# Kernel tuning notes

Measured on AMD Instinct MI355X. Metric: run time of the kernel, lower is better.

The kernel has to match this reference:

```python
import math
import jax
import jax.numpy as jnp
from jax import lax

D_MODEL = 1024
BATCH = 8
SEQ = 4096
DEPTH = 2

GRID_W = 64
CTX_LEN = 256
N_EVEN = (DEPTH + 1) // 2
N_ODD = DEPTH // 2
N_MOD = 9
D_FF = 2816
NORM_EPS = 1e-6
MIX_WIDTH = D_MODEL
A_WIDTH = MIX_WIDTH // 2
A_HEADS = 4
A_QK_DIM = A_WIDTH // (2 * A_HEADS)
A_V_DIM = 2 * A_QK_DIM
B_WIDTH = MIX_WIDTH - A_WIDTH
AB_IN = 3 * A_WIDTH + 3 * B_WIDTH
HY_IN = 3 * B_WIDTH
HY_ORDER = 2
HY_SHORT = 3
HY_EMB = 33
HY_BANDS = (HY_EMB - 1) // 2
HY_FILTER_HID = 64
HY_INNER = 2
HY_FILTER_STD = 0.03
HY_TARGET = 1e-2
HY_MAX_DECAY = math.log(HY_TARGET) / 0.3
HY_MIN_DECAY = math.log(HY_TARGET) / 1.5
C_WIDTH = MIX_WIDTH
C_HEADS = 16
C_HEAD_DIM = C_WIDTH // C_HEADS
NA_ROWS_MAX = 8
NA_COLS = 16
ROPE_BASE = 10000.0
QBLOCK = 128


def rmsnorm(x, w):
    xf = x.astype(jnp.float32)
    y = xf * lax.rsqrt(jnp.mean(xf * xf, axis=-1, keepdims=True) + NORM_EPS)
    return (y * w.astype(jnp.float32)).astype(x.dtype)


def adaln_in(h, gain, mod, k):
    return rmsnorm(h, gain) * (1.0 + mod[:, 3 * k + 1]) + mod[:, 3 * k]


def swiglu(h, w1, w3, w2):
    return (jax.nn.silu(h @ w1) * (h @ w3)) @ w2


def macaron(h, gain, mod, k, w1, w3, w2):
    return h + 0.5 * mod[:, 3 * k + 2] * swiglu(adaln_in(h, gain, mod, k), w1, w3, w2)


def axial_rope(x):
    n = x.shape[1]
    t = jnp.arange(n)
    pos = (t // GRID_W, t % GRID_W)
    half = x.shape[-1] // 2
    nf = half // 2
    inv_freq = ROPE_BASE ** (-jnp.arange(nf, dtype=jnp.float32) / nf)
    bshape = (1, n) + (1,) * (x.ndim - 3) + (nf,)
    parts = []
    for a in range(2):
        ang = pos[a].astype(jnp.float32)[:, None] * inv_freq
        cos = jnp.cos(ang).reshape(bshape).astype(x.dtype)
        sin = jnp.sin(ang).reshape(bshape).astype(x.dtype)
        xa = x[..., a * half:(a + 1) * half]
        x1, x2 = xa[..., :nf], xa[..., nf:]
        parts += [x1 * cos - x2 * sin, x1 * sin + x2 * cos]
    return jnp.concatenate(parts, axis=-1)


def diff_attend(q, k, v, lam):
    s = jnp.einsum('bqhmd,bkhmd->bhmqk', q, k).astype(jnp.float32) * (A_QK_DIM ** -0.5)
    p = jax.nn.softmax(s, axis=-1)
    a = (p[:, :, 0] - lam * p[:, :, 1]).astype(v.dtype)
    return jnp.einsum('bhqk,bkhd->bqhd', a, v)


def plain_attend(q, k, v):
    s = jnp.einsum('bqhd,bkhd->bhqk', q, k).astype(jnp.float32) * (q.shape[-1] ** -0.5)
    p = jax.nn.softmax(s, axis=-1).astype(v.dtype)
    return jnp.einsum('bhqk,bkhd->bqhd', p, v)


def short_conv(u, w, b):
    n = u.shape[1]
    pad = HY_SHORT // 2
    up = jnp.pad(u, ((0, 0), (pad, pad), (0, 0)))
    return sum(up[:, j:j + n] * w[j] for j in range(HY_SHORT)) + b


def hyena_filters(n, f_w0, f_b0, f_w1, f_b1, f_freq, f_wout):
    t = jnp.linspace(0.0, 1.0, n, dtype=jnp.float32)[:, None]
    w = (2.0 * math.pi / n) * jnp.arange(n, dtype=jnp.float32)[:, None]
    bands = jnp.linspace(1e-4, HY_BANDS - 1, HY_BANDS, dtype=jnp.float32)[None, :]
    z = jnp.concatenate([t, jnp.cos(bands * w), -jnp.sin(bands * w)], axis=-1)
    hid = jnp.sin(f_freq * (z @ f_w0 + f_b0))
    for i in range(HY_INNER):
        hid = jnp.sin(f_freq * (hid @ f_w1[i] + f_b1[i]))
    filt = (hid @ f_wout).reshape(n, HY_ORDER, 2, B_WIDTH)
    deltas = jnp.abs(jnp.linspace(HY_MIN_DECAY, HY_MAX_DECAY, B_WIDTH, dtype=jnp.float32))
    window = jnp.exp(-t * deltas)
    return filt * window[:, None, None, :]


def long_conv_bidir(v, h_fwd, h_bwd, skip):
    n = v.shape[1]
    taps = jnp.concatenate([h_fwd, jnp.zeros_like(h_fwd[:1]), h_bwd[:0:-1]], axis=0)
    taps_f = jnp.fft.rfft(taps.astype(jnp.float32), n=2 * n, axis=0)
    v_f = jnp.fft.rfft(v.astype(jnp.float32), n=2 * n, axis=1)
    y = jnp.fft.irfft(v_f * taps_f[None], n=2 * n, axis=1)[:, :n]
    return (y + v.astype(jnp.float32) * skip.astype(jnp.float32)).astype(v.dtype)


def hyena(u, conv_w, conv_b, f_w0, f_b0, f_w1, f_b1, f_freq, f_wout, hy_b):
    n = u.shape[1]
    u = short_conv(u, conv_w, conv_b)
    x1, x2, v = jnp.split(u, 3, axis=-1)
    filt = hyena_filters(n, f_w0, f_b0, f_w1, f_b1, f_freq, f_wout)
    z = x1 * long_conv_bidir(v, filt[:, 0, 0], filt[:, 0, 1], hy_b[0])
    z = x2 * long_conv_bidir(z, filt[:, 1, 0], filt[:, 1, 1], hy_b[1])
    return z


def mixer_ab(h_lat, h_ctx, w_in, w_out, lam_p, subln_w, conv_w, conv_b,
             f_w0, f_b0, f_w1, f_b1, f_freq, f_wout, hy_b, layer, need_ctx):
    bsz, n, _ = h_lat.shape
    n_ctx = h_ctx.shape[1]
    lam_init = 0.8 - 0.6 * math.exp(-0.3 * layer)
    lam = (jnp.exp(jnp.sum(lam_p[0] * lam_p[1]).astype(jnp.float32))
           - jnp.exp(jnp.sum(lam_p[2] * lam_p[3]).astype(jnp.float32)) + lam_init)

    def head_out(o):
        return (rmsnorm(o, subln_w) * (1.0 - lam_init)).reshape(o.shape[0], o.shape[1], A_WIDTH)

    def hy(u):
        return hyena(u, conv_w, conv_b, f_w0, f_b0, f_w1, f_b1, f_freq, f_wout, hy_b)

    u_l = h_lat @ w_in
    q_l = axial_rope(u_l[..., :A_WIDTH].reshape(bsz, n, A_HEADS, 2, A_QK_DIM))
    k_l = axial_rope(u_l[..., A_WIDTH:2 * A_WIDTH].reshape(bsz, n, A_HEADS, 2, A_QK_DIM))
    v_l = u_l[..., 2 * A_WIDTH:3 * A_WIDTH].reshape(bsz, n, A_HEADS, A_V_DIM)
    if need_ctx:
        u_c = h_ctx @ w_in
        kv_c = u_c[..., A_WIDTH:3 * A_WIDTH]
    else:
        kv_c = h_ctx @ w_in[:, A_WIDTH:3 * A_WIDTH]
    k_c = kv_c[..., :A_WIDTH].reshape(bsz, n_ctx, A_HEADS, 2, A_QK_DIM)
    v_c = kv_c[..., A_WIDTH:].reshape(bsz, n_ctx, A_HEADS, A_V_DIM)
    k_all = jnp.concatenate([k_c, k_l], axis=1)
    v_all = jnp.concatenate([v_c, v_l], axis=1)
    nb = n // QBLOCK
    q_blk = q_l.reshape(bsz, nb, QBLOCK, A_HEADS, 2, A_QK_DIM).swapaxes(0, 1)
    o_l = lax.map(lambda qb: diff_attend(qb, k_all, v_all, lam), q_blk)
    a_l = head_out(o_l.swapaxes(0, 1).reshape(bsz, n, A_HEADS, A_V_DIM))
    b_l = hy(u_l[..., 3 * A_WIDTH:])
    y_l = jnp.concatenate([a_l, b_l], axis=-1) @ w_out
    y_c = None
    if need_ctx:
        q_c = u_c[..., :A_WIDTH].reshape(bsz, n_ctx, A_HEADS, 2, A_QK_DIM)
        a_c = head_out(diff_attend(q_c, k_c, v_c, lam))
        b_c = hy(u_c[..., 3 * A_WIDTH:])
        y_c = jnp.concatenate([a_c, b_c], axis=-1) @ w_out
    return y_l, y_c


def neighbourhood_attention(q, k, v, k_ctx, v_ctx, rpb):
    bsz, n, nh, dh = q.shape
    rows = n // GRID_W
    kr = min(NA_ROWS_MAX, rows)
    kc = NA_COLS
    scale = dh ** -0.5
    qg = q.reshape(bsz, rows, GRID_W, nh, dh)
    kg = k.reshape(bsz, rows, GRID_W, nh, dh)
    vg = v.reshape(bsz, rows, GRID_W, nh, dh)
    cols = jnp.arange(GRID_W)
    col_start = jnp.clip(cols - kc // 2, 0, GRID_W - kc)
    col_idx = col_start[:, None] + jnp.arange(kc)[None, :]
    col_off = col_idx - cols[:, None] + (NA_COLS - 1)
    rpb_cols = rpb[:, :, col_off]

    def row_step(args):
        r, q_row = args
        rs = jnp.clip(r - kr // 2, 0, rows - kr)
        k_nb = lax.dynamic_slice_in_dim(kg, rs, kr, axis=1)[:, :, col_idx]
        v_nb = lax.dynamic_slice_in_dim(vg, rs, kr, axis=1)[:, :, col_idx]
        row_off = rs + jnp.arange(kr) - r + (NA_ROWS_MAX - 1)
        bias = rpb_cols[:, row_off].transpose(0, 2, 1, 3)
        s_lat = jnp.einsum('bchd,brckhd->bhcrk', q_row, k_nb).astype(jnp.float32) * scale + bias
        s_ctx = jnp.einsum('bchd,bkhd->bhck', q_row, k_ctx).astype(jnp.float32) * scale
        s = jnp.concatenate([s_lat.reshape(bsz, nh, GRID_W, kr * kc), s_ctx], axis=-1)
        p = jax.nn.softmax(s, axis=-1).astype(v.dtype)
        p_lat = p[..., :kr * kc].reshape(bsz, nh, GRID_W, kr, kc)
        return (jnp.einsum('bhcrk,brckhd->bchd', p_lat, v_nb)
                + jnp.einsum('bhck,bkhd->bchd', p[..., kr * kc:], v_ctx))

    out = lax.map(row_step, (jnp.arange(rows), qg.swapaxes(0, 1)))
    return out.swapaxes(0, 1).reshape(bsz, n, nh * dh)


def mixer_c(h_lat, h_ctx, w_in, w_out, rpb, need_ctx):
    bsz, n, _ = h_lat.shape
    n_ctx = h_ctx.shape[1]
    u_l = (h_lat @ w_in).reshape(bsz, n, 3, C_HEADS, C_HEAD_DIM)
    if need_ctx:
        u_c = (h_ctx @ w_in).reshape(bsz, n_ctx, 3, C_HEADS, C_HEAD_DIM)
        k_c, v_c = u_c[:, :, 1], u_c[:, :, 2]
    else:
        kv_c = (h_ctx @ w_in[:, C_WIDTH:]).reshape(bsz, n_ctx, 2, C_HEADS, C_HEAD_DIM)
        k_c, v_c = kv_c[:, :, 0], kv_c[:, :, 1]
    o_l = neighbourhood_attention(u_l[:, :, 0], u_l[:, :, 1], u_l[:, :, 2], k_c, v_c, rpb)
    y_l = o_l @ w_out
    y_c = None
    if need_ctx:
        y_c = plain_attend(u_c[:, :, 0], k_c, v_c).reshape(bsz, n_ctx, C_WIDTH) @ w_out
    return y_l, y_c


def setup_inputs(seed: int = 0) -> dict:
    key = jax.random.key(seed)
    ks = jax.random.split(key, 27)
    f32 = jnp.float32
    D = D_MODEL

    def nrm(k, shape, scale):
        return jax.random.normal(k, shape, f32) * scale

    return {
        'x': nrm(ks[0], (BATCH, SEQ, D), 1.0),
        'c': nrm(ks[1], (BATCH, D), 1.0),
        'ctx': nrm(ks[2], (BATCH, CTX_LEN, D), 1.0),
        'c_ctx': nrm(ks[3], (D,), 1.0),
        'mod_w': nrm(ks[4], (DEPTH, D, N_MOD * D), 0.5 * D ** -0.5),
        'mod_b': nrm(ks[5], (DEPTH, N_MOD * D), 0.02),
        'norm_w': 1.0 + nrm(ks[6], (DEPTH, 3, D), 0.02),
        'ffn_w1': nrm(ks[7], (DEPTH, 2, D, D_FF), D ** -0.5),
        'ffn_w3': nrm(ks[8], (DEPTH, 2, D, D_FF), D ** -0.5),
        'ffn_w2': nrm(ks[9], (DEPTH, 2, D_FF, D), D_FF ** -0.5),
        'ab_w_in': nrm(ks[10], (N_EVEN, D, AB_IN), D ** -0.5),
        'ab_w_out': nrm(ks[11], (N_EVEN, MIX_WIDTH, D), MIX_WIDTH ** -0.5),
# ... rest of the reference not shown
```

## Files before the change

### kernel.hip

```cpp
#include <hip/hip_runtime.h>
#include <hip/hip_cooperative_groups.h>
#include <cstdio>
namespace cg = cooperative_groups;

#define DI __device__ __forceinline__
#define LAS __attribute__((address_space(3)))
typedef unsigned short bf16_t;
typedef short bf16x8 __attribute__((ext_vector_type(8)));
typedef float f32x4 __attribute__((ext_vector_type(4)));
typedef float f32x16 __attribute__((ext_vector_type(16)));
typedef unsigned u32x4 __attribute__((ext_vector_type(4)));
typedef unsigned u32x2 __attribute__((ext_vector_type(2)));

constexpr int D = 1024, SEQ = 4096, NB = 8, NCTX = 256, DFF = 2816;
constexpr int ML = NB * SEQ, MC = NB * NCTX, MT = ML + MC;
constexpr int NMOD = 9;
constexpr int LDS_BYTES = 131072;
constexpr int LDS_TOTAL = 163840;
constexpr int LDS_XST = LDS_TOTAL - 16;

constexpr size_t AL(size_t x) { return (x + 255) & ~(size_t)255; }
constexpr size_t WS_CTXS = 0;
constexpr size_t WS_HN   = AL(WS_CTXS + (size_t)MC * D * 4);
constexpr size_t WS_BIG  = AL(WS_HN + (size_t)MT * D * 2);
// ... 203 lines not shown
            for (int m = 0; m < 4; ++m)
#pragma unroll
                for (int bj = 0; bj < 2; ++bj) xv[m][bj] = *(const u32x4*)(xp + (size_t)m * 16 * D + bj * HALF);
#pragma unroll
            for (int m = 0; m < 4; ++m)
#pragma unroll
                for (int bj = 0; bj < 2; ++bj) {
                    const f32x4 d0 = gv[bj][0] * acc[ai][bj][m][0], d1 = gv[bj][1] * acc[ai][bj][m][1];
                    const u32x4 x = xv[m][bj]; u32x4 ov;
                    ov[0] = pk2(bflo(x[0]) + d0[0], bfhi(x[0]) + d0[1]); ov[1] = pk2(bflo(x[1]) + d0[2], bfhi(x[1]) + d0[3]);
                    ov[2] = pk2(bflo(x[2]) + d1[0], bfhi(x[2]) + d1[1]); ov[3] = pk2(bflo(x[3]) + d1[2], bfhi(x[3]) + d1[3]);
                    if (!ATOMIC) *(u32x4*)(xp + (size_t)m * 16 * D + bj * HALF) = ov;
                }
            xp += 128 * D;
        }
    }
};
typedef EpiResidT<false> EpiResid;
struct EpiRope {
    static constexpr bool PERM = false;
    bf16_t* O; const float* rope;
    DI void operator()(const f32x4 (&acc)[2][2][4][2], const Unit& u, int wr, int wc, int fr, int fq) const {
        const int rt = u.pm * BM; const bool islat = rt < ML;
        const int r0 = rt + wr * 64 + fr, cb = u.pn * BM + wc * 32 + 4 * fq, ax = wc & 1;
#pragma unroll
        for (int ai = 0; ai < 2; ++ai) {
            f32x4 csa[4], csb[4];
#pragma unroll
            for (int m = 0; m < 4; ++m) { const int row = r0 + ai * HALF + m * 16; const int t = row & 4095; const int pos = ax ? (t & 63) : (t >> 6);
                csa[m] = (f32x4){1.f, 0.f, 1.f, 0.f}; csb[m] = csa[m];
                if (islat) { csa[m] = *(const f32x4*)(rope + (pos * 16 + 4 * fq) * 2); csb[m] = *(const f32x4*)(rope + (pos * 16 + 4 * fq) * 2 + 4); } }
#pragma unroll
            for (int m = 0; m < 4; ++m) {
                const int row = r0 + ai * HALF + m * 16;
                f32x4 cs0 = csa[m], cs1 = csb[m];
                if (u.pn < 2) { cs0 *= 0.18033688011112042f; cs1 *= 0.18033688011112042f; }
#pragma unroll
                for (int bj = 0; bj < 2; ++bj) {
                    const f32x4 x1 = acc[ai][bj][m][0], x2 = acc[ai][bj][m][1];
                    const float c0 = cs0[0], s0 = cs0[1], c1 = cs0[2], s1 = cs0[3], c2 = cs1[0], s2 = cs1[1], c3 = cs1[2], s3 = cs1[3];
                    u32x2 o1, o2;
                    o1[0] = pk2(x1[0] * c0 - x2[0] * s0, x1[1] * c1 - x2[1] * s1); o1[1] = pk2(x1[2] * c2 - x2[2] * s2, x1[3] * c3 - x2[3] * s3);
                    o2[0] = pk2(x1[0] * s0 + x2[0] * c0, x1[1] * s1 + x2[1] * c1); o2[1] = pk2(x1[2] * s2 + x2[2] * c2, x1[3] * s3 + x2[3] * c3);
                    bf16_t* dst = O + (size_t)row * 1024 + cb + bj * HALF;
                    *(u32x2*)dst = o1; *(u32x2*)(dst + 16) = o2;
                }
            }
        }
    }
};
struct EpiStore {
    static constexpr bool PERM = true;
    bf16_t* O; size_t ldc; int qtiles;
    DI void operator()(const f32x4 (&acc)[2][2][4][2], const Unit& u, int wr, int wc, int fr, int fq) const {
        const int row0 = u.pm * BM + wr * 64 + fr; const size_t col0 = (size_t)u.pn * BM + wc * 32 + 8 * fq; const float qs = u.pn < qtiles ? 0.18033688011112042f : 1.f;
#pragma unroll
        for (int ai = 0; ai < 2; ++ai)
#pragma unroll
            for (int m = 0; m < 4; ++m) { bf16_t* rowp = O + (size_t)(row0 + ai * HALF + m * 16) * ldc + col0;
#pragma unroll
                for (int bj = 0; bj < 2; ++bj) { const f32x4 v0 = acc[ai][bj][m][0] * qs, v1 = acc[ai][bj][m][1] * qs; u32x4 o;
                    o[0] = pk2(v0[0], v0[1]); o[1] = pk2(v0[2], v0[3]); o[2] = pk2(v1[0], v1[1]); o[3] = pk2(v1[2], v1[3]);
                    *(u32x4*)(rowp + bj * HALF) = o; } }
    }
};
}

template <class Epi>
DI void run_gemm(unsigned char* shm, const bf16_t* A, const bf16_t* Bt, int M, int N, int K, const Epi& E, int rot = 0) {
    pg8::Gemm g{A, Bt, M, N, K, K};
    const int G = (int)gridDim.x;
    pg8::StaticOrder S; S.init(M, N, G, ((int)blockIdx.x + G - rot % G) % G);
    pg8::gemm_phase<Epi, pg8::StaticOrder>((LAS unsigned char*)shm, g, S, E);
    __syncthreads();
}
template <int NKC, class Epi>
DI void run_gemm_splitk(unsigned char* shm, const bf16_t* A, const bf16_t* Bt, int pm0, int npm, const Epi& E) {
    pg8::Gemm g{A, Bt, 0, 1024, 256, NKC * 256};
    pg8::SplitKOrder<NKC> S; S.init(pm0, npm, (int)gridDim.x, (int)blockIdx.x);
    pg8::gemm_phase<Epi, pg8::SplitKOrder<NKC>>((LAS unsigned char*)shm, g, S, E);
    __syncthreads();
}

DI void transpose_tile(float* tile  , const float* src, int N, bf16_t* dst, int K, int k0, int n0, int mode) {
    const int tid = tidx();
    {   const int kr = tid >> 6, nc = (tid & 63) * 4;
        f32x4 v[8];
#pragma unroll
        for (int q = 0; q < 8; ++q) v[q] = *(const f32x4*)(src + (size_t)(k0 + kr + 8 * q) * N + n0 + nc);
#pragma unroll
        for (int q = 0; q < 8; ++q) { float* t = tile + (kr + 8 * q) * 257 + nc; t[0] = v[q][0]; t[1] = v[q][1]; t[2] = v[q][2]; t[3] = v[q][3]; } }
    __syncthreads();
    {   const int nr = tid >> 1, kc = (tid & 1) * 32; const int n = n0 + nr;
        const int drow = mode == 0 ? n : ((n >> 7) * 256 + (n & 127) + (mode == 2 ? 128 : 0));
        bf16_t* d = dst + (size_t)drow * K + k0 + kc;
#pragma unroll
        for (int c = 0; c < 4; ++c) { u32x4 o;
#pragma unroll
            for (int i = 0; i < 4; ++i) o[i] = pk2(tile[(kc + 8 * c + 2 * i) * 257 + nr], tile[(kc + 8 * c + 2 * i + 1) * 257 + nr]);
            *(u32x4*)(d + 8 * c) = o; } }
    __syncthreads();
}

DI void prep_mod_unit(PP p, float* lds, int u) {
    const int tid = tidx(), layer = u / 36, cb = u % 36, w = tid >> 6, lane = tid & 63;
    float* s = lds;
    float* red = lds + 1024 * 12;
    for (int i = tid; i < 9 * 1024; i += 512) { const int bb = i >> 10, k = i & 1023; const float v = bb < 8 ? p->in[1][bb * 1024 + k] : p->in[3][k]; s[k * 12 + bb] = silu_f(v); }
    __syncthreads();
    const float* wp = p->in[4] + (size_t)layer * 1024 * 9216 + cb * 256 + lane * 4;
    f32x4 acc[9];
#pragma unroll
    for (int b = 0; b < 9; ++b) acc[b] = (f32x4){0.f, 0.f, 0.f, 0.f};
#pragma unroll 4
    for (int k = w; k < 1024; k += 8) { const f32x4 wv = *(const f32x4*)(wp + (size_t)k * 9216);
        const f32x4 s0 = *(const f32x4*)(s + k * 12), s1 = *(const f32x4*)(s + k * 12 + 4); const float s8 = s[k * 12 + 8];
        acc[0] += wv * s0[0]; acc[1] += wv * s0[1]; acc[2] += wv * s0[2]; acc[3] += wv * s0[3];
        acc[4] += wv * s1[0]; acc[5] += wv * s1[1]; acc[6] += wv * s1[2]; acc[7] += wv * s1[3]; acc[8] += wv * s8; }
#pragma unroll
    for (int b = 0; b < 9; ++b) *(f32x4*)(red + (w * 9 + b) * 256 + lane * 4) = acc[b];
    __syncthreads();
    float* mod = (float*)(p->ws + WS_MOD) + (size_t)layer * 9 * 9216;
    for (int i = tid; i < 9 * 256; i += 512) { const int b = i >> 8, c = i & 255; const int cg_ = cb * 256 + c; float a = p->in[5][layer * 9216 + cg_];
#pragma unroll
        for (int q = 0; q < 8; ++q) a += red[(q * 9 + b) * 256 + c];
        mod[(size_t)b * 9216 + cg_] = a; }
    __syncthreads();
}

DI void prep_filter_unit(PP p, float* lds, int n, int j0, bf16_t* out) {
    const int tid = tidx();
    float* zf = lds;
    float* hA = lds + 16 * 36;
    float* hB = hA + 16 * 64;
    float* w0s = hB + 16 * 64;
    float* w1s = w0s + 33 * 64;
    const float* w0 = p->in[16]; const float* b0 = p->in[17]; const float* w1 = p->in[18]; const float* b1 = p->in[19]; const float* fr = p->in[20]; const float* wo = p->in[21]; const float* hyb = p->in[22];
    for (int i = tid; i < 33 * 16; i += 512) *(f32x4*)(w0s + 4 * i) = *(const f32x4*)(w0 + 4 * i);
    for (int i = tid; i < 2048; i += 512) *(f32x4*)(w1s + 4 * i) = *(const f32x4*)(w1 + 4 * i);
    for (int i = tid; i < 16 * 33; i += 512) { const int jj = i / 33, e = i % 33; const int j = j0 + jj;
        const float t = (float)j / (float)(n - 1); const float wt = (float)j / (float)n;
        float v;
        if (e == 0) v = t; else { const int k = (e - 1) & 15; const float band = 1e-4f + (float)k * ((15.f - 1e-4f) / 15.f); v = e <= 16 ? cos_turns(band * wt) : -sin_turns(band * wt); }
        zf[jj * 36 + e] = v; }
    __syncthreads();
    for (int i = tid; i < 1024; i += 512) { const int jj = i >> 6, m = i & 63; float a = b0[m];
        for (int e = 0; e < 33; ++e) a += zf[jj * 36 + e] * w0s[e * 64 + m];
        hA[jj * 64 + m] = sin_rad(fr[m] * a); }
    __syncthreads();
    for (int i = tid; i < 1024; i += 512) { const int jj = i >> 6, m = i & 63; float a = b1[m];
        for (int e = 0; e < 64; ++e) a += hA[jj * 64 + e] * w1s[e * 64 + m];
        hB[jj * 64 + m] = sin_rad(fr[m] * a); }
    __syncthreads();
    for (int i = tid; i < 1024; i += 512) { const int jj = i >> 6, m = i & 63; float a = b1[64 + m];
        for (int e = 0; e < 64; ++e) a += hB[jj * 64 + e] * w1s[4096 + e * 64 + m];
        hA[jj * 64 + m] = sin_rad(fr[m] * a); }
    __syncthreads();
    const float dmin = -3.0701134573253945f, dmax = -15.350567286626972f;
    {   const int col0 = tid * 4;
        f32x4 acc[16];
#pragma unroll
        for (int jj = 0; jj < 16; ++jj) acc[jj] = (f32x4){0.f, 0.f, 0.f, 0.f};
#pragma unroll 1
        for (int k4 = 0; k4 < 16; ++k4) {
            const f32x4 wa = *(const f32x4*)(wo + (size_t)(4 * k4 + 0) * 2048 + col0), wb = *(const f32x4*)(wo + (size_t)(4 * k4 + 1) * 2048 + col0),
                        wc_ = *(const f32x4*)(wo + (size_t)(4 * k4 + 2) * 2048 + col0), wd = *(const f32x4*)(wo + (size_t)(4 * k4 + 3) * 2048 + col0);
#pragma unroll
            for (int jj = 0; jj < 16; ++jj) { const f32x4 h = *(const f32x4*)(hA + jj * 64 + 4 * k4); acc[jj] += wa * h[0] + wb * h[1] + wc_ * h[2] + wd * h[3]; }
        }
#pragma unroll
        for (int q = 0; q < 4; ++q) {
            const int col = col0 + q; const int c = col & 511, od = col >> 9;
            const float delta = fabsf(dmin + (dmax - dmin) * ((float)c / 511.f));
            float v[16];
#pragma unroll
            for (int jj = 0; jj < 16; ++jj) { const int j = j0 + jj; const float t = (float)j / (float)(n - 1); v[jj] = acc[jj][q] * __expf(-t * delta); }
            if (j0 == 0 && (od & 1) == 0) v[0] += hyb[(od >> 1) * 512 + c];
            u32x4 o0, o1;
#pragma unroll
            for (int i = 0; i < 4; ++i) { o0[i] = pk2(v[2 * i], v[2 * i + 1]); o1[i] = pk2(v[8 + 2 * i], v[8 + 2 * i + 1]); }
            bf16_t* dst = out + (size_t)col * n + j0;
            *(u32x4*)dst = o0; *(u32x4*)(dst + 8) = o1;
        }
    }
    __syncthreads();
}

DI void norm_rows(PP p, int layer, int k, bool copy, int row_begin, int nrows, int gw, int nw);
DI void phase_prep(PP p, unsigned char* shm, int stage) {
    float* lds = (float*)shm;
    constexpr int NU_MOD = 72, NU_FL = 256, NU_FC = 16, NU_ROPE = 1, NU_TR = 2624, NU_S0 = NU_MOD + NU_FL + NU_FC + NU_ROPE, NU_NORM = MT / 256;
    const int ubeg = stage == 0 ? 0 : NU_S0 - NU_NORM, uend = stage == 0 ? NU_S0 : NU_S0 + NU_TR;
    for (int u0 = ubeg + (int)blockIdx.x; u0 < uend; u0 += gridDim.x) {
        int u = u0;
        if (stage == 1 && u < NU_S0) { norm_rows(p, 0, 0, true, (u - ubeg) * 256, (u - ubeg) * 256 + 256, tidx() >> 6, 8); continue; }
        if (u < NU_MOD) { prep_mod_unit(p, lds, u); continue; }
        u -= NU_MOD;
        if (u < NU_FL) { prep_filter_unit(p, lds, 4096, u * 16, (bf16_t*)(p->ws + WS_HL)); continue; }
        u -= NU_FL;
        if (u < NU_FC) { prep_filter_unit(p, lds, 256, u * 16, (bf16_t*)(p->ws + WS_HC)); continue; }
        u -= NU_FC;
        if (u < NU_ROPE) { float* rope = (float*)(p->ws + WS_ROPE);
            for (int i = tidx(); i < 1024; i += 512) { const int pos = i >> 4, f = i & 15; const float inv = exp2f(-(float)f * (13.287712379549449f / 16.f)); const float a = (float)pos * inv * 0.15915494309189535f; rope[2 * i] = cos_turns(a); rope[2 * i + 1] = sin_turns(a); }
            continue; }
        u -= NU_ROPE;
        const float* src; bf16_t* dst; int K, N, mode, tile;
        if (u < 2112) { const int job = u / 176; tile = u % 176; const int lf = job / 3, kind = job % 3;
            if (kind < 2) { src = p->in[7 + kind] + (size_t)lf * 1024 * 2816; K = 1024; N = 2816; dst = (bf16_t*)(p->ws + WS_W13T) + (size_t)lf * 5632 * 1024; mode = 1 + kind; }
            else { src = p->in[9] + (size_t)lf * 2816 * 1024; K = 2816; N = 1024; dst = (bf16_t*)(p->ws + WS_W2T) + (size_t)lf * 1024 * 2816; mode = 0; } }
        else { u -= 2112;
            if (u < 384) { const int job = u / 192; tile = u % 192; src = p->in[job ? 23 : 10]; K = 1024; N = 3072; dst = (bf16_t*)(p->ws + (job ? WS_NAIN : WS_ABIN)); mode = 0; }
            else { u -= 384; const int job = u / 64; tile = u % 64; src = p->in[job ? 24 : 11]; K = 1024; N = 1024; dst = (bf16_t*)(p->ws + (job ? WS_NAOUT : WS_ABOUT)); mode = 0; } }
        const int ntn = N / 256; const int k0 = (tile / ntn) * 64, n0 = (tile % ntn) * 256;
        transpose_tile(lds, src, N, dst, K, k0, n0, mode);
    }
}

DI void norm_rows(PP p, int layer, int k, bool copy, int row_begin, int nrows, int gw, int nw) {
    const int lane = tidx() & 63;
    const float* gn = p->in[6] + (size_t)(layer * 3 + k) * D;
    const float* mod = (const float*)(p->ws + WS_MOD) + (size_t)layer * 9 * 9216;
    bf16_t* hn = (bf16_t*)(p->ws + WS_HN);
    bf16_t* xs = (bf16_t*)(p->ws + WS_XS);
    for (int row0 = row_begin + gw * 4; row0 < nrows; row0 += nw * 4) {
        const bool islat = row0 < ML; const int bb = islat ? (row0 >> 12) : 8;
        float x[4][2][8]; float ss[4];
        if (copy) { const float* src = islat ? p->in[0] + (size_t)row0 * D : p->in[2] + (size_t)(row0 - ML) * D;
#pragma unroll
            for (int j = 0; j < 4; ++j)
#pragma unroll
                for (int q = 0; q < 2; ++q) { const f32x4 a = *(const f32x4*)(src + (size_t)j * D + q * 512 + lane * 8), c = *(const f32x4*)(src + (size_t)j * D + q * 512 + lane * 8 + 4);
                    for (int i = 0; i < 4; ++i) { x[j][q][i] = a[i]; x[j][q][4 + i] = c[i]; } }
        } else { const bf16_t* src = xs + (size_t)row0 * D;
#pragma unroll
            for (int j = 0; j < 4; ++j)
#pragma unroll
                for (int q = 0; q < 2; ++q) { const u32x4 v = *(const u32x4*)(src + (size_t)j * D + q * 512 + lane * 8);
                    for (int i = 0; i < 4; ++i) { x[j][q][2 * i] = bflo(v[i]); x[j][q][2 * i + 1] = bfhi(v[i]); } }
        }
        const float* sh = mod + (size_t)bb * 9216 + (3 * k) * D; const float* sc = sh + D;
        float gg[2][8], s0[2][8];
#pragma unroll
        for (int q = 0; q < 2; ++q)
#pragma unroll
            for (int hh = 0; hh < 2; ++hh) { const int c = q * 512 + lane * 8 + 4 * hh; const f32x4 g = *(const f32x4*)(gn + c), s1 = *(const f32x4*)(sc + c), sv = *(const f32x4*)(sh + c);
                for (int i = 0; i < 4; ++i) { gg[q][4 * hh + i] = g[i] * (1.f + s1[i]); s0[q][4 * hh + i] = sv[i]; } }
#pragma unroll
        for (int j = 0; j < 4; ++j) { float a = 0.f;
#pragma unroll
            for (int q = 0; q < 2; ++q)
#pragma unroll
                for (int i = 0; i < 8; ++i) a += x[j][q][i] * x[j][q][i];
            ss[j] = rsqrtf(wave_sum(a, lane) * (1.f / D) + 1e-6f); }
        if (copy) {
#pragma unroll
            for (int j = 0; j < 4; ++j)
#pragma unroll
                for (int q = 0; q < 2; ++q) { u32x4 o; for (int i = 0; i < 4; ++i) o[i] = pk2(x[j][q][2 * i], x[j][q][2 * i + 1]);
                    *(u32x4*)(xs + (size_t)(row0 + j) * D + q * 512 + lane * 8) = o; } }
#pragma unroll
        for (int j = 0; j < 4; ++j)
#pragma unroll
            for (int q = 0; q < 2; ++q) { u32x4 o;
                for (int i = 0; i < 4; ++i) o[i] = pk2(x[j][q][2 * i] * ss[j] * gg[q][2 * i] + s0[q][2 * i], x[j][q][2 * i + 1] * ss[j] * gg[q][2 * i + 1] + s0[q][2 * i + 1]);
                *(u32x4*)(hn + (size_t)(row0 + j) * D + q * 512 + lane * 8) = o; }
    }
}
DI void phase_norm(PP p, int layer, int k, int nrows, bool copy) { norm_rows(p, layer, k, copy, 0, nrows, (int)blockIdx.x * 8 + (tidx() >> 6), (int)gridDim.x * 8); }
DI void phase_final_norm(PP p) {
    const int lane = tidx() & 63, gw = blockIdx.x * 8 + (tidx() >> 6), nw = gridDim.x * 8;
    const float* gn = p->in[26];
    const bf16_t* xs = (const bf16_t*)(p->ws + WS_XS);
    for (int row0 = gw * 4; row0 < ML; row0 += nw * 4) {
        float x[4][2][8];
#pragma unroll
        for (int j = 0; j < 4; ++j)
#pragma unroll
            for (int q = 0; q < 2; ++q) { const u32x4 v = *(const u32x4*)(xs + (size_t)(row0 + j) * D + q * 512 + lane * 8);
                for (int i = 0; i < 4; ++i) { x[j][q][2 * i] = bflo(v[i]); x[j][q][2 * i + 1] = bfhi(v[i]); } }
        float g[2][8];
#pragma unroll
        for (int q = 0; q < 2; ++q)
#pragma unroll
            for (int hh = 0; hh < 2; ++hh) { const f32x4 gv = *(const f32x4*)(gn + q * 512 + lane * 8 + 4 * hh); for (int i = 0; i < 4; ++i) g[q][4 * hh + i] = gv[i]; }
#pragma unroll
        for (int j = 0; j < 4; ++j) { float a = 0.f;
#pragma unroll
            for (int q = 0; q < 2; ++q)
#pragma unroll
                for (int i = 0; i < 8; ++i) a += x[j][q][i] * x[j][q][i];
            const float rstd = rsqrtf(wave_sum(a, lane) * (1.f / D) + 1e-6f);
            float* dst = p->out + (size_t)(row0 + j) * D;
#pragma unroll
            for (int q = 0; q < 2; ++q)
#pragma unroll
                for (int hh = 0; hh < 2; ++hh) { f32x4 y; for (int i = 0; i < 4; ++i) y[i] = x[j][q][4 * hh + i] * rstd * g[q][4 * hh + i];
                    *(f32x4*)(dst + q * 512 + lane * 8 + 4 * hh) = y; } }
    }
}

#define MFMA32(a, b, c) __builtin_amdgcn_mfma_f32_32x32x16_bf16((a), (b), (c), 0, 0, 0)
template <int DVT> struct FA { f32x16 o[DVT]; float m, l; };

template <int DVT, bool NAB>
DI void fa_tile(FA<DVT>& st, const bf16x8 (&qf)[4], const bf16x8 (&kf)[4], const bf16x8 (&vf)[DVT][2], float cscale,
                const float* rpbrow  , int idx0, int lo) {
    f32x16 s;
#pragma unroll
    for (int r = 0; r < 16; ++r) s[r] = 0.f;
#pragma unroll
    for (int kk = 0; kk < 4; ++kk) s = MFMA32(kf[kk], qf[kk], s);
    float sv[16]; float mx = -1e30f;
#pragma unroll
    for (int r = 0; r < 16; ++r) {
        float v = s[r] * cscale;
        if (NAB) { const int idx = idx0 + 16 * (r >> 3) + (r & 7); const bool valid = (unsigned)(idx - lo) < 16u; v = valid ? v + rpbrow[valid ? idx : 0] : -1e30f; }
        sv[r] = v; mx = fmaxf(mx, v);
    }
    mx = fmaxf(mx, __shfl_xor(mx, 32));
    const float mnew = fmaxf(st.m, mx);
    if (__any(mnew > st.m)) {
// ... 61 lines not shown
        for (int sub = 0; sub < 2; ++sub) { f32x16 S[2];
#pragma unroll
            for (int qt = 0; qt < 2; ++qt)
#pragma unroll
                for (int r = 0; r < 16; ++r) S[qt][r] = 0.f;
#pragma unroll
            for (int kk = 0; kk < 4; ++kk) { const bf16x8 kf = *(LAS const bf16x8*)(lds + aK + sub * 32 * DA_KS + 32 * kk);
#pragma unroll
                for (int qt = 0; qt < 2; ++qt) { const bf16x8 qf = *(LAS const bf16x8*)(lds + aQ + qt * 32 * DA_KS + 32 * kk); S[qt] = MFMA32(kf, qf, S[qt]); } }
#pragma unroll
            for (int qt = 0; qt < 2; ++qt)
#pragma unroll
                for (int r = 0; r < 16; ++r) mx[qt] = fmaxf(mx[qt], S[qt][r]); }
#pragma unroll
        for (int qt = 0; qt < 2; ++qt) mref[qt] = fmaxf(mx[qt], shx(mx[qt], lane, 32)); }
    for (int kt = 0; kt < nkt; ++kt) {
        const bool more = kt + 1 < nkt;
        if (__any(fmaxf(pmp[0], pmp[1]) > 32768.f)) {
#pragma unroll
            for (int qt = 0; qt < 2; ++qt) { const float pm = fmaxf(pmp[qt], shx(pmp[qt], lane, 32));
                const float kk_ = pm > 32768.f ? floorf(__builtin_amdgcn_logf(pm)) : 0.f; const float f_ = __builtin_amdgcn_exp2f(-kk_);
#pragma unroll
                for (int dt = 0; dt < 4; ++dt)
#pragma unroll
                    for (int r = 0; r < 16; ++r) o[qt][dt][r] *= f_;
                lsum[qt] *= f_; mref[qt] += kk_; } }
        pmp[0] = 0.f; pmp[1] = 0.f;
        LAS const unsigned char* sb = lds + (kt & 1) * DA_STAGE;
#pragma unroll
        for (int sub = 0; sub < 2; ++sub) {
            if (more) { if (sub == 0) DA_LOADK(kt + 1); else DA_LOADV(kt + 1); }
            f32x16 S[2];
#pragma unroll
            for (int qt = 0; qt < 2; ++qt)
#pragma unroll
                for (int r = 0; r < 16; ++r) S[qt][r] = 0.f;
#pragma unroll
            for (int kk = 0; kk < 4; ++kk) { const bf16x8 kf = *(LAS const bf16x8*)(sb + aK + sub * 32 * DA_KS + 32 * kk);
#pragma unroll
                for (int qt = 0; qt < 2; ++qt) { const bf16x8 qf = *(LAS const bf16x8*)(lds + aQ + qt * 32 * DA_KS + 32 * kk); S[qt] = MFMA32(kf, qf, S[qt]); }
                if (kk != 3) __builtin_amdgcn_sched_barrier(0); }
            bf16x8 pf[2][2];
#pragma unroll
            for (int qt = 0; qt < 2; ++qt) {
#pragma unroll
                for (int r = 0; r < 16; ++r) { S[qt][r] = __builtin_amdgcn_exp2f(S[qt][r] - mref[qt]); lsum[qt] += S[qt][r]; }
#pragma unroll
                for (int r = 0; r < 16; r += 2) pmp[qt] = fmaxf(fmaxf(pmp[qt], S[qt][r]), S[qt][r + 1]);
#pragma unroll
                for (int j = 0; j < 2; ++j) { u32x4 t; t[0] = pk2(S[qt][8 * j], S[qt][8 * j + 1]); t[1] = pk2(S[qt][8 * j + 2], S[qt][8 * j + 3]); t[2] = pk2(S[qt][8 * j + 4], S[qt][8 * j + 5]); t[3] = pk2(S[qt][8 * j + 6], S[qt][8 * j + 7]); pf[qt][j] = __builtin_bit_cast(bf16x8, t); }
            }
#pragma unroll
            for (int dt = 0; dt < 4; ++dt)
#pragma unroll
                for (int j = 0; j < 2; ++j) { const bf16x8 vf = *(LAS const bf16x8*)(sb + aV + dt * 32 * DA_VS + sub * 64 + 32 * j);
                    o[0][dt] = MFMA32(vf, pf[0][j], o[0][dt]); o[1][dt] = MFMA32(vf, pf[1][j], o[1][dt]);
                    if (j == 1) __builtin_amdgcn_sched_barrier(0); }
            if (more) { if (sub == 0) DA_STOREK((kt + 1) & 1); else DA_STOREV((kt + 1) & 1); }
        }
        __syncthreads();
    }
#undef DA_TOK
#undef DA_LOADK
#undef DA_LOADV
#undef DA_STOREK
#undef DA_STOREV
    const float* lp = p->in[12];
    float la = wave_sum(lp[lane] * lp[64 + lane], lane), lb = wave_sum(lp[128 + lane] * lp[192 + lane], lane);
    const float lam = __expf(la) - __expf(lb) + 0.2f;
    float* ob = (float*)shm;
    float inv[2];
#pragma unroll
    for (int qt = 0; qt < 2; ++qt) inv[qt] = 1.f / (lsum[qt] + shx(lsum[qt], lane, 32));
    if (map == 1) {
#pragma unroll
        for (int qt = 0; qt < 2; ++qt)
#pragma unroll
            for (int dt = 0; dt < 4; ++dt)
#pragma unroll
                for (int r = 0; r < 16; ++r) ob[(32 * dt + 16 * (r >> 3) + 8 * g + (r & 7)) * 256 + 64 * qs + 32 * qt + i] = o[qt][dt][r] * inv[qt];
    }
    __syncthreads();
    if (map == 0) {
        const float* sw = p->in[13];
#pragma unroll
        for (int qt = 0; qt < 2; ++qt) {
            float ss = 0.f;
#pragma unroll
            for (int dt = 0; dt < 4; ++dt) {
#pragma unroll
                for (int r = 0; r < 16; ++r) { const float v = o[qt][dt][r] * inv[qt] - lam * ob[(32 * dt + 16 * (r >> 3) + 8 * g + (r & 7)) * 256 + 64 * qs + 32 * qt + i]; o[qt][dt][r] = v; ss += v * v; }
                __builtin_amdgcn_sched_barrier(0); }
            ss += shx(ss, lane, 32);
            const float rstd = rsqrtf(ss * (1.f / 128.f) + 1e-6f) * 0.8f;
            bf16_t* dst = (bf16_t*)(p->ws + (VAR ? WS_END : WS_HN)) + (size_t)(qtok0 + 64 * qs + 32 * qt + i) * 1024 + h * 128;
#pragma unroll
            for (int dt = 0; dt < 4; ++dt)
#pragma unroll
                for (int rr = 0; rr < 2; ++rr) { const int dv = 32 * dt + 16 * rr + 8 * g; u32x4 ov;
#pragma unroll
                    for (int e = 0; e < 4; ++e) ov[e] = pk2(o[qt][dt][8 * rr + 2 * e] * rstd * sw[dv + 2 * e], o[qt][dt][8 * rr + 2 * e + 1] * rstd * sw[dv + 2 * e + 1]);
                    *(u32x4*)(dst + dv) = ov; }
        }
    }
    __syncthreads();
}

constexpr int VP = 4616, VPAD = 256;
constexpr int HY_G0 = 8 * VP * 2;
constexpr int GLEN = 8192 + 64;
constexpr int HY_G1 = HY_G0 + GLEN * 2 + 64;
static_assert(HY_G1 + GLEN * 2 <= LDS_BYTES, "lds");

DI void shortconv8(const bf16_t* row, int t, int n, float w0, float w1, float w2, float bias, float (&o)[8]) {
    const u32x4 c = *(const u32x4*)(row + t);
    float x[10];
    x[0] = t > 0 ? bf2f(row[t - 1]) : 0.f; x[9] = t + 8 < n ? bf2f(row[t + 8]) : 0.f;
#pragma unroll
    for (int e = 0; e < 4; ++e) { x[1 + 2 * e] = bflo(c[e]); x[2 + 2 * e] = bfhi(c[e]); }
#pragma unroll
    for (int e = 0; e < 8; ++e) o[e] = w0 * x[e] + w1 * x[e + 1] + w2 * x[e + 2] + bias;
}

DI void hy_fill_g(LAS unsigned char* lds, const bf16_t* hf, const bf16_t* hb) {
    const int t = tidx();
    const u32x4 F = *(const u32x4*)(hf + 8 * t), B = *(const u32x4*)(hb + 8 * t);
    const unsigned fn = t < 511 ? hf[8 * t + 8] : 0u, bn = t < 511 ? hb[8 * t + 8] : 0u, f0 = hf[0];
    u32x4 g1f, g0f, g0b, g1b;
    g1f[0] = (F[3] >> 16) | (F[3] << 16); g1f[1] = (F[2] >> 16) | (F[2] << 16); g1f[2] = (F[1] >> 16) | (F[1] << 16); g1f[3] = (F[0] >> 16) | (F[0] << 16);
    g0f[0] = fn | (F[3] & 0xffff0000u); g0f[1] = (F[3] & 0xffffu) | (F[2] & 0xffff0000u); g0f[2] = (F[2] & 0xffffu) | (F[1] & 0xffff0000u); g0f[3] = (F[1] & 0xffffu) | (F[0] & 0xffff0000u);
    g0b = B; if (t == 0) g0b[0] = (B[0] & 0xffff0000u) | f0;
    g1b[0] = (B[0] >> 16) | (B[1] << 16); g1b[1] = (B[1] >> 16) | (B[2] << 16); g1b[2] = (B[2] >> 16) | (B[3] << 16); g1b[3] = (B[3] >> 16) | (bn << 16);
    *(LAS u32x4*)(lds + HY_G1 + 2 * (4088 - 8 * t)) = g1f; *(LAS u32x4*)(lds + HY_G0 + 2 * (4088 - 8 * t)) = g0f;
    *(LAS u32x4*)(lds + HY_G0 + 2 * (4096 + 8 * t)) = g0b; *(LAS u32x4*)(lds + HY_G1 + 2 * (4096 + 8 * t)) = g1b;
    if (t < 16) *(LAS u32x4*)(lds + (t < 8 ? HY_G0 : HY_G1) + 2 * (8192 + 8 * (t & 7))) = zero4();
}

DI void hy_conv(LAS const unsigned char* lds, int w, int lane, f32x16 (&acc)[2][2]) {
    const int i = lane & 31, g = lane >> 5, pi = kperm(i);
#pragma unroll
    for (int mt = 0; mt < 2; ++mt)
#pragma unroll
        for (int nt = 0; nt < 2; ++nt)
#pragma unroll
            for (int r = 0; r < 16; ++r) acc[mt][nt][r] = 0.f;
    const int abase = ((pi & 1) ? HY_G1 : HY_G0) + 2 * (4096 - pi + 8 * g - (pi & 1));
    const int bbase = ((i & 7) * VP + VPAD + 64 * (8 * w + (i >> 3)) + 8 * g) * 2;
    for (int dl = 8 * w - 63; dl <= 8 * w + 7; ++dl) {
        bf16x8 af[2][4];
#pragma unroll
        for (int mt = 0; mt < 2; ++mt)
#pragma unroll
            for (int kk = 0; kk < 4; ++kk) {
                LAS const unsigned* ap = (LAS const unsigned*)(lds + abase - 128 * dl - 64 * mt + 32 * kk);
                u32x4 t; t[0] = ap[0]; t[1] = ap[1]; t[2] = ap[2]; t[3] = ap[3];
                af[mt][kk] = __builtin_bit_cast(bf16x8, t);
            }
#pragma unroll
        for (int nt = 0; nt < 2; ++nt) {
            if (dl >= 8 * w + 4 * nt - 63 && dl <= 8 * w + 4 * nt + 3) {
                bf16x8 bfr[4];
#pragma unroll
                for (int kk = 0; kk < 4; ++kk) bfr[kk] = *(LAS const bf16x8*)(lds + bbase + 512 * nt - 128 * dl + 32 * kk);
#pragma unroll
                for (int mt = 0; mt < 2; ++mt)
#pragma unroll
                    for (int kk = 0; kk < 4; ++kk) acc[mt][nt] = MFMA32(af[mt][kk], bfr[kk], acc[mt][nt]);
            }
        }
    }
}

DI void hyena_unit(PP p, unsigned char* shm, int c) {
    LAS unsigned char* lds = (LAS unsigned char*)shm;
    const int tid = tidx(), w = tid >> 6, lane = tid & 63, i = lane & 31, g = lane >> 5;
    const bf16_t* UT = (const bf16_t*)(p->ws + WS_BIG) + (size_t)MT * 1024 + (size_t)512 * MT;
    const float* cw = p->in[14]; const float* cbias = p->in[15];
    const bf16_t* HL = (const bf16_t*)(p->ws + WS_HL);
    for (int q = tid; q < 8 * 64; q += 512) { const int b = q >> 6, e = q & 63; const int off = (e < 32 ? e * 8 : 4096 + VPAD + (e - 32) * 8);
        *(LAS u32x4*)(lds + (b * VP + off) * 2) = zero4(); }
    {   const int ch = 1024 + c; const float w0 = cw[ch], w1 = cw[1536 + ch], w2 = cw[3072 + ch], bs = cbias[ch];
#pragma unroll
        for (int qq = 0; qq < 8; ++qq) { const int q = tid + 512 * qq; const int b = q >> 9, t = (q & 511) * 8; float o[8];
            shortconv8(UT + (size_t)ch * MT + b * SEQ, t, SEQ, w0, w1, w2, bs, o);
            u32x4 v; for (int e = 0; e < 4; ++e) v[e] = pk2(o[2 * e], o[2 * e + 1]);
            *(LAS u32x4*)(lds + (b * VP + VPAD + t) * 2) = v; } }
    hy_fill_g(lds, HL + (size_t)(0 * 512 + c) * 4096, HL + (size_t)(1 * 512 + c) * 4096);
    __syncthreads();
    f32x16 acc[2][2];
    hy_conv(lds, w, lane, acc);
    __syncthreads();
    {   const int ch = c; const float w0 = cw[ch], w1 = cw[1536 + ch], w2 = cw[3072 + ch], bs = cbias[ch]; const int b = i & 7;
#pragma unroll
        for (int mt = 0; mt < 2; ++mt)
#pragma unroll
            for (int nt = 0; nt < 2; ++nt)
#pragma unroll
                for (int rr = 0; rr < 2; ++rr) { const int t = 64 * (8 * w + 4 * nt + (i >> 3)) + 32 * mt + 16 * rr + 8 * g; float o[8];
                    shortconv8(UT + (size_t)ch * MT + b * SEQ, t, SEQ, w0, w1, w2, bs, o);
                    u32x4 v; for (int e = 0; e < 4; ++e) v[e] = pk2(o[2 * e] * acc[mt][nt][8 * rr + 2 * e], o[2 * e + 1] * acc[mt][nt][8 * rr + 2 * e + 1]);
                    *(LAS u32x4*)(lds + (b * VP + VPAD + t) * 2) = v; } }
    hy_fill_g(lds, HL + (size_t)(2 * 512 + c) * 4096, HL + (size_t)(3 * 512 + c) * 4096);
    __syncthreads();
    hy_conv(lds, w, lane, acc);
    {   const int ch = 512 + c; const float w0 = cw[ch], w1 = cw[1536 + ch], w2 = cw[3072 + ch], bs = cbias[ch]; const int b = i & 7;
        bf16_t* BT = (bf16_t*)(p->ws + WS_BT) + (size_t)c * MT;
#pragma unroll
        for (int mt = 0; mt < 2; ++mt)
#pragma unroll
            for (int nt = 0; nt < 2; ++nt)
#pragma unroll
                for (int rr = 0; rr < 2; ++rr) { const int t = 64 * (8 * w + 4 * nt + (i >> 3)) + 32 * mt + 16 * rr + 8 * g; float o[8];
                    shortconv8(UT + (size_t)ch * MT + b * SEQ, t, SEQ, w0, w1, w2, bs, o);
                    u32x4 v; for (int e = 0; e < 4; ++e) v[e] = pk2(o[2 * e] * acc[mt][nt][8 * rr + 2 * e], o[2 * e + 1] * acc[mt][nt][8 * rr + 2 * e + 1]);
                    *(u32x4*)(BT + b * SEQ + t) = v; } }
    __syncthreads();
}

DI void hyena_ctx_unit(PP p, unsigned char* shm, int c) {
    float* lds = (float*)shm;
    float* vv = lds; float* x1 = lds + 2048; float* x2 = lds + 4096; float* zz = lds + 6144; float* g1 = lds + 8192; float* g2 = g1 + 512;
    const int tid = tidx();
    const bf16_t* UT = (const bf16_t*)(p->ws + WS_BIG) + (size_t)MT * 1024 + (size_t)512 * MT;
    const float* cw = p->in[14]; const float* cbias = p->in[15];
    const bf16_t* HC = (const bf16_t*)(p->ws + WS_HC);
    for (int q = tid; q < 3 * 2048; q += 512) { const int part = q >> 11, r = q & 2047, b = r >> 8, t = r & 255; const int ch = part * 512 + c;
        const bf16_t* row = UT + (size_t)ch * MT + ML + b * NCTX;
        const float xm = t > 0 ? bf2f(row[t - 1]) : 0.f, x0 = bf2f(row[t]), xp = t < 255 ? bf2f(row[t + 1]) : 0.f;
        const float v = cw[ch] * xm + cw[1536 + ch] * x0 + cw[3072 + ch] * xp + cbias[ch];
        (part == 0 ? x1 : part == 1 ? x2 : vv)[r] = v; }
    for (int q = tid; q < 1024; q += 512) { const int o = q >> 9, e = q & 511; const int d = e - 256;
        float v = 0.f;
        if (d >= 0 && d < 256) v = bf2f(HC[(size_t)((o * 2 + 0) * 512 + c) * 256 + d]); else if (d < 0 && d > -256) v = bf2f(HC[(size_t)((o * 2 + 1) * 512 + c) * 256 - d]);
        (o ? g2 : g1)[e] = v; }
    __syncthreads();
    for (int q = tid; q < 2048; q += 512) { const int b = q >> 8, t = q & 255; float a = 0.f;
        for (int s = 0; s < 256; ++s) a += g1[t - s + 256] * vv[b * 256 + s];
        zz[q] = x1[q] * a; }
    __syncthreads();
    bf16_t* BT = (bf16_t*)(p->ws + WS_BT) + (size_t)c * MT + ML;
    for (int q = tid; q < 2048; q += 512) { const int b = q >> 8, t = q & 255; float a = 0.f;
        for (int s = 0; s < 256; ++s) a += g2[t - s + 256] * zz[b * 256 + s];
        BT[q] = f2bf(x2[q] * a); }
    __syncthreads();
}

template <int VAR>
DI void phase_ab_mix(PP p, unsigned char* shm, int mask) {
    constexpr int NU_A = 512, NU_H = 512, NU_AC = 32, NU_HC = 512;
    for (int u0 = blockIdx.x; u0 < NU_A + NU_H + NU_AC + NU_HC; u0 += gridDim.x) {
        int u = u0;
        if (!(mask & 1) && u < NU_A) continue;
        if (!(mask & 2) && u >= NU_A && u < NU_A + NU_H) continue;
        if (!(mask & 4) && u >= NU_A + NU_H) continue;
        if (u < NU_A) { const int rnd = u >> 8, wg = u & 255; const int pair = rnd * 16 + (wg & 7) * 2 + (wg >> 7), qb = (wg >> 3) & 15;
            const int b = pair >> 2, h = pair & 3; diffattn_unit<VAR>(p, shm, b, h, b * SEQ + qb * 256, 4 + 64); continue; }
        u -= NU_A;
        if (u < NU_H) { hyena_unit(p, shm, u); continue; }
        u -= NU_H;
        if (u < NU_AC) { const int b = u >> 2, h = u & 3; diffattn_unit<0>(p, shm, b, h, ML + b * NCTX, 4); continue; }
        u -= NU_AC;
        hyena_ctx_unit(p, shm, u);
    }
}

DI void phase_bt_transpose(PP p, unsigned char* shm) {
    bf16_t* tile = (bf16_t*)shm;
    const bf16_t* BT = (const bf16_t*)(p->ws + WS_BT); bf16_t* AB = (bf16_t*)(p->ws + WS_HN);
    const int tid = tidx();
    for (int u = blockIdx.x; u < 8 * (MT / 256); u += gridDim.x) {
        const int c0 = (u & 7) * 64, t0 = (u >> 3) * 256;
        {   u32x4 v[4];
#pragma unroll
            for (int k = 0; k < 4; ++k) { const int q = tid + 512 * k; const int cr = q >> 5, tc = (q & 31) * 8; v[k] = *(const u32x4*)(BT + (size_t)(c0 + cr) * MT + t0 + tc); }
#pragma unroll
            for (int k = 0; k < 4; ++k) { const int q = tid + 512 * k; const int cr = q >> 5, tc = (q & 31) * 8; *(u32x4*)(tile + cr * 264 + tc) = v[k]; } }
        __syncthreads();
#pragma unroll
        for (int k = 0; k < 4; ++k) { const int q = tid + 512 * k; const int tr = q >> 3, cc = (q & 7) * 8; u32x4 o;
#pragma unroll
            for (int e = 0; e < 4; ++e) o[e] = (unsigned)tile[(cc + 2 * e) * 264 + tr] | ((unsigned)tile[(cc + 2 * e + 1) * 264 + tr] << 16);
            *(u32x4*)(AB + (size_t)(t0 + tr) * 1024 + 512 + c0 + cc) = o; }
        __syncthreads();
    }
}

constexpr int NA_KS = 144, NA_VS = 144;
constexpr int NA_KB = 64 * NA_KS, NA_STAGE = 2 * 64 * 144, NA_RPB = 2 * NA_STAGE;
DI void na_unit(PP p, unsigned char* shm, int u) {
    LAS unsigned char* lds = (LAS unsigned char*)shm;
    const int tid = tidx(), w = tid >> 6, lane = tid & 63, i = lane & 31, g = lane >> 5;
    const int b = u >> 8, h = (u >> 4) & 15, rg = u & 15;
    const int r = 4 * rg + (w >> 1), half = w & 1;
    float* rpb = (float*)(shm + NA_RPB);
    for (int q = tid; q < 15 * 128; q += 512) { const int ro = q >> 7, idx = (q & 127) - 48; rpb[q] = (idx >= 0 && idx < 31) ? p->in[25][(size_t)h * 465 + ro * 31 + idx] * 1.4426950408889634f : 0.f; }
    const bf16_t* QK = (const bf16_t*)(p->ws + WS_BIG);
    const bf16_t* VT = QK + (size_t)MT * 2048;
// ... 284 lines not shown
```

Measured before the change: 4.474 ms.

## Fold subln weight into out-proj, prefetch norm rows, split hyena store loop

Moves the per-channel diff-attention subln scale out of the attention epilogue and folds it into the rows of the transposed output-projection weight during prep. Norm rows now software-prefetch the next group of bf16 rows into registers while processing the current one. The Hyena epilogue first multiplies accumulators by the short-conv output and then packs and stores them in a separate loop. The mod GEMV unroll factor is raised from 4 to 8. Together these trim epilogue arithmetic and hide load latency, at the cost of more register pressure and a rowscale indexing scheme (kk<512, kk&127) that must match the head layout exactly.

```diff
diff --git a/kernel.hip b/kernel.hip
--- a/kernel.hip
+++ b/kernel.hip
@@ -309,14 +309,15 @@
     __syncthreads();
 }
 
-DI void transpose_tile(float* tile  , const float* src, int N, bf16_t* dst, int K, int k0, int n0, int mode) {
+DI void transpose_tile(float* tile  , const float* src, int N, bf16_t* dst, int K, int k0, int n0, int mode, const float* rowscale = nullptr) {
     const int tid = tidx();
     {   const int kr = tid >> 6, nc = (tid & 63) * 4;
         f32x4 v[8];
 #pragma unroll
         for (int q = 0; q < 8; ++q) v[q] = *(const f32x4*)(src + (size_t)(k0 + kr + 8 * q) * N + n0 + nc);
 #pragma unroll
-        for (int q = 0; q < 8; ++q) { float* t = tile + (kr + 8 * q) * 257 + nc; t[0] = v[q][0]; t[1] = v[q][1]; t[2] = v[q][2]; t[3] = v[q][3]; } }
+        for (int q = 0; q < 8; ++q) { const int kk_ = k0 + kr + 8 * q; const float rs_ = (rowscale && kk_ < 512) ? rowscale[kk_ & 127] : 1.f;
+            float* t = tile + (kr + 8 * q) * 257 + nc; t[0] = v[q][0] * rs_; t[1] = v[q][1] * rs_; t[2] = v[q][2] * rs_; t[3] = v[q][3] * rs_; } }
     __syncthreads();
     {   const int nr = tid >> 1, kc = (tid & 1) * 32; const int n = n0 + nr;
         const int drow = mode == 0 ? n : ((n >> 7) * 256 + (n & 127) + (mode == 2 ? 128 : 0));
@@ -339,7 +340,7 @@
     f32x4 acc[9];
 #pragma unroll
     for (int b = 0; b < 9; ++b) acc[b] = (f32x4){0.f, 0.f, 0.f, 0.f};
-#pragma unroll 4
+#pragma unroll 8
     for (int k = w; k < 1024; k += 8) { const f32x4 wv = *(const f32x4*)(wp + (size_t)k * 9216);
         const f32x4 s0 = *(const f32x4*)(s + k * 12), s1 = *(const f32x4*)(s + k * 12 + 4); const float s8 = s[k * 12 + 8];
         acc[0] += wv * s0[0]; acc[1] += wv * s0[1]; acc[2] += wv * s0[2]; acc[3] += wv * s0[3];
@@ -439,7 +440,7 @@
             if (u < 384) { const int job = u / 192; tile = u % 192; src = p->in[job ? 23 : 10]; K = 1024; N = 3072; dst = (bf16_t*)(p->ws + (job ? WS_NAIN : WS_ABIN)); mode = 0; }
             else { u -= 384; const int job = u / 64; tile = u % 64; src = p->in[job ? 24 : 11]; K = 1024; N = 1024; dst = (bf16_t*)(p->ws + (job ? WS_NAOUT : WS_ABOUT)); mode = 0; } }
         const int ntn = N / 256; const int k0 = (tile / ntn) * 64, n0 = (tile % ntn) * 256;
-        transpose_tile(lds, src, N, dst, K, k0, n0, mode);
+        transpose_tile(lds, src, N, dst, K, k0, n0, mode, src == p->in[11] ? p->in[13] : nullptr);
     }
 }
 
@@ -449,7 +450,14 @@
     const float* mod = (const float*)(p->ws + WS_MOD) + (size_t)layer * 9 * 9216;
     bf16_t* hn = (bf16_t*)(p->ws + WS_HN);
     bf16_t* xs = (bf16_t*)(p->ws + WS_XS);
-    for (int row0 = row_begin + gw * 4; row0 < nrows; row0 += nw * 4) {
+    u32x4 nx[4][2];
+    const int step = nw * 4;
+    if (!copy && row_begin + gw * 4 < nrows) { const bf16_t* src = xs + (size_t)(row_begin + gw * 4) * D;
+#pragma unroll
+        for (int j = 0; j < 4; ++j)
+#pragma unroll
+            for (int q = 0; q < 2; ++q) nx[j][q] = *(const u32x4*)(src + (size_t)j * D + q * 512 + lane * 8); }
+    for (int row0 = row_begin + gw * 4; row0 < nrows; row0 += step) {
         const bool islat = row0 < ML; const int bb = islat ? (row0 >> 12) : 8;
         float x[4][2][8]; float ss[4];
         if (copy) { const float* src = islat ? p->in[0] + (size_t)row0 * D : p->in[2] + (size_t)(row0 - ML) * D;
@@ -458,12 +466,17 @@
 #pragma unroll
                 for (int q = 0; q < 2; ++q) { const f32x4 a = *(const f32x4*)(src + (size_t)j * D + q * 512 + lane * 8), c = *(const f32x4*)(src + (size_t)j * D + q * 512 + lane * 8 + 4);
                     for (int i = 0; i < 4; ++i) { x[j][q][i] = a[i]; x[j][q][4 + i] = c[i]; } }
-        } else { const bf16_t* src = xs + (size_t)row0 * D;
+        } else {
 #pragma unroll
             for (int j = 0; j < 4; ++j)
 #pragma unroll
-                for (int q = 0; q < 2; ++q) { const u32x4 v = *(const u32x4*)(src + (size_t)j * D + q * 512 + lane * 8);
+                for (int q = 0; q < 2; ++q) { const u32x4 v = nx[j][q];
                     for (int i = 0; i < 4; ++i) { x[j][q][2 * i] = bflo(v[i]); x[j][q][2 * i + 1] = bfhi(v[i]); } }
+            if (row0 + step < nrows) { const bf16_t* src = xs + (size_t)(row0 + step) * D;
+#pragma unroll
+                for (int j = 0; j < 4; ++j)
+#pragma unroll
+                    for (int q = 0; q < 2; ++q) nx[j][q] = *(const u32x4*)(src + (size_t)j * D + q * 512 + lane * 8); }
         }
         const float* sh = mod + (size_t)bb * 9216 + (3 * k) * D; const float* sc = sh + D;
         float gg[2][8], s0[2][8];
@@ -691,7 +704,6 @@
     }
     __syncthreads();
     if (map == 0) {
-        const float* sw = p->in[13];
 #pragma unroll
         for (int qt = 0; qt < 2; ++qt) {
             float ss = 0.f;
@@ -708,7 +720,7 @@
 #pragma unroll
                 for (int rr = 0; rr < 2; ++rr) { const int dv = 32 * dt + 16 * rr + 8 * g; u32x4 ov;
 #pragma unroll
-                    for (int e = 0; e < 4; ++e) ov[e] = pk2(o[qt][dt][8 * rr + 2 * e] * rstd * sw[dv + 2 * e], o[qt][dt][8 * rr + 2 * e + 1] * rstd * sw[dv + 2 * e + 1]);
+                    for (int e = 0; e < 4; ++e) ov[e] = pk2(o[qt][dt][8 * rr + 2 * e] * rstd, o[qt][dt][8 * rr + 2 * e + 1] * rstd);
                     *(u32x4*)(dst + dv) = ov; }
         }
     }
@@ -821,7 +833,15 @@
 #pragma unroll
                 for (int rr = 0; rr < 2; ++rr) { const int t = 64 * (8 * w + 4 * nt + (i >> 3)) + 32 * mt + 16 * rr + 8 * g; float o[8];
                     shortconv8(UT + (size_t)ch * MT + b * SEQ, t, SEQ, w0, w1, w2, bs, o);
-                    u32x4 v; for (int e = 0; e < 4; ++e) v[e] = pk2(o[2 * e] * acc[mt][nt][8 * rr + 2 * e], o[2 * e + 1] * acc[mt][nt][8 * rr + 2 * e + 1]);
+#pragma unroll
+                    for (int e = 0; e < 8; ++e) acc[mt][nt][8 * rr + e] *= o[e]; }
+#pragma unroll
+        for (int mt = 0; mt < 2; ++mt)
+#pragma unroll
+            for (int nt = 0; nt < 2; ++nt)
+#pragma unroll
+                for (int rr = 0; rr < 2; ++rr) { const int t = 64 * (8 * w + 4 * nt + (i >> 3)) + 32 * mt + 16 * rr + 8 * g;
+                    u32x4 v; for (int e = 0; e < 4; ++e) v[e] = pk2(acc[mt][nt][8 * rr + 2 * e], acc[mt][nt][8 * rr + 2 * e + 1]);
                     *(u32x4*)(BT + b * SEQ + t) = v; } }
     __syncthreads();
 }
```

After: 4.417 ms. No clear change (-1.3%).
